# Optimization experiments

Measured on AMD Instinct MI355X. Metric: run time of the kernel, lower is better.

The kernel has to match this reference:

```python
"""Two layers of a conditioned hybrid causal decoder trunk.

Layer i uses token mixer (i mod 2): 0 -> LongNet-style mixture of causal dilated
sliding-window attentions (NoPE), 1 -> gated linear attention (GLA, chunked).
Every token mixer is followed by a gated ConvFFN channel mixer. Every sub-layer is
pre-RMSNorm + adaLN (shift, scale, gate from the per-sequence conditioning c),
with plain residual adds, and there is one final RMSNorm.

Inputs:  x (BATCH, SEQ, D_MODEL) float32, c (BATCH, D_MODEL) float32, plus weights.
Output:  (BATCH, SEQ, D_MODEL).
"""
import jax, jax.numpy as jnp
from jax import lax

D_MODEL = 1024
BATCH = 2
SEQ = 8192
DEPTH = 2

N_MIXERS = 2
EPS = 1e-6

DSW_PATTERNS = ((128, 1), (512, 4), (2048, 16))
DSW_GROUPS = len(DSW_PATTERNS)
DSW_HEADS = 16
DSW_HEAD_DIM = D_MODEL // DSW_HEADS
DSW_IN_DIM = 3 * DSW_GROUPS * DSW_HEADS * DSW_HEAD_DIM

GLA_HEADS = 4
GLA_DK = D_MODEL // 2
GLA_DV = D_MODEL
GLA_HK = GLA_DK // GLA_HEADS
GLA_HV = GLA_DV // GLA_HEADS
GLA_GATE_RANK = 16
GLA_TAU = 16.0
GLA_CHUNK = 64
GLA_SPLITS = (GLA_DK, 2 * GLA_DK, 2 * GLA_DK + GLA_DV, 2 * GLA_DK + GLA_DV + GLA_GATE_RANK)
GLA_IN_DIM = 2 * GLA_DK + 2 * GLA_DV + GLA_GATE_RANK

FFN_DIM = 2816
CONV_WIDTH = 3

N_ATTN_LAYERS = (DEPTH + 1) // N_MIXERS
N_GLA_LAYERS = DEPTH // N_MIXERS


def rms_norm(x, gain):
    xf = x.astype(jnp.float32)
    y = xf * lax.rsqrt(jnp.mean(xf * xf, axis=-1, keepdims=True) + EPS)
    return (y * gain.astype(jnp.float32)).astype(x.dtype)


def modulate(x, gain, shift, scale):
    return rms_norm(x, gain) * (1 + scale[:, None, :]) + shift[:, None, :]


def dilated_window_attention(q, k, v, window, dilation):
    """q,k,v: (B,S,H,E). Query t attends to keys t - j*dilation, j = 0..window//dilation.
    Keys are gathered by stride: positions are regrouped by residue mod dilation, where
    the pattern becomes a causal band of n_keys+1 keys; the band is covered by
    (previous block, current block) pairs of length n_keys.
    Returns normalised output (B,S,H,E) float32 and log softmax denominator (B,S,H)."""
    B, S, H, E = q.shape
    n_keys = window // dilation
    L = S // dilation
    nb = -(-L // n_keys)
    L_pad = nb * n_keys

    def to_blocks(t):
        t = t.reshape(B, L, dilation, H, E).transpose(0, 2, 1, 3, 4)
        t = jnp.pad(t, ((0, 0), (0, 0), (0, L_pad - L), (0, 0), (0, 0)))
        return t.reshape(B, dilation, nb, n_keys, H, E)

    def with_prev(t):
        prev = jnp.pad(t, ((0, 0), (0, 0), (1, 0), (0, 0), (0, 0), (0, 0)))[:, :, :-1]
        return jnp.concatenate([prev, t], axis=3)

    qb = to_blocks(q)
    kb = with_prev(to_blocks(k))
    vb = with_prev(to_blocks(v))

    s = jnp.einsum('brnqhe,brnkhe->brnhqk', qb, kb,
                   preferred_element_type=jnp.float32) * (E ** -0.5)
    qi = jnp.arange(n_keys)[:, None] + n_keys
    kj = jnp.arange(2 * n_keys)[None, :]
    dist = qi - kj
    band = (dist >= 0) & (dist <= n_keys)
    not_first = (jnp.arange(nb) > 0)[:, None, None]
    valid = band[None] & (not_first | (kj >= n_keys)[None])
    s = jnp.where(valid[:, None], s, -jnp.inf)

    m = jnp.max(s, axis=-1, keepdims=True)
    p = jnp.exp(s - m)
    denom = jnp.sum(p, axis=-1, keepdims=True)
    o = jnp.einsum('brnhqk,brnkhe->brnqhe', p / denom, vb.astype(jnp.float32))
    lse = jnp.swapaxes((m + jnp.log(denom))[..., 0], 3, 4)

    def from_blocks(t):
        t = t.reshape((B, dilation, L_pad) + t.shape[4:])[:, :, :L]
        t = jnp.swapaxes(t, 1, 2)
        return t.reshape((B, S) + t.shape[3:])

    return from_blocks(o), from_blocks(lse)


def dilated_mixture_attention(h, w_in, w_out):
    """Token mixer A. h: (B,S,D). One combined q/k/v projection partitioned over the
    three (window, dilation) head groups; head j of every group forms one mixture slot,
    combined by softmax denominators (LongNet); slots concatenated -> output projection."""
    B, S, _ = h.shape
    qkv = (h @ w_in).reshape(B, S, 3, DSW_GROUPS, DSW_HEADS, DSW_HEAD_DIM)
    outs, lses = [], []
    for g, (window, dilation) in enumerate(DSW_PATTERNS):
        o, lse = dilated_window_attention(qkv[:, :, 0, g], qkv[:, :, 1, g], qkv[:, :, 2, g],
                                          window, dilation)
        outs.append(o)
        lses.append(lse)
    weights = jax.nn.softmax(jnp.stack(lses, axis=0), axis=0)
    o = jnp.sum(weights[..., None] * jnp.stack(outs, axis=0), axis=0)
    return o.reshape(B, S, D_MODEL).astype(h.dtype) @ w_out


def gated_linear_attention(h, w_in, w_gate, b_gate, norm_gain, w_out):
    """Token mixer B (GLA). S_t = diag(a_t) S_{t-1} + k_t^T v_t, o_t = q_t S_t,
    a_t = sigmoid(x W1 W2 + b)^(1/tau); chunked: exact intra-chunk part plus
    inter-chunk recurrence over chunk states."""
    B, S, _ = h.shape
    f32 = jnp.float32
    q, k, v, g_low, r = jnp.split(h @ w_in, list(GLA_SPLITS), axis=-1)
    log_a = jax.nn.log_sigmoid((g_low @ w_gate + b_gate).astype(f32)) / GLA_TAU

    nc = S // GLA_CHUNK

    def chunks(t, hd):
        return t.astype(f32).reshape(B, nc, GLA_CHUNK, GLA_HEADS, hd)

    q = chunks(q, GLA_HK) * (GLA_HK ** -0.5)
    k = chunks(k, GLA_HK)
    v = chunks(v, GLA_HV)
    b = jnp.cumsum(chunks(log_a, GLA_HK), axis=2)
    b_last = b[:, :, -1:]
    q_dec = q * jnp.exp(b)
    k_dec = k * jnp.exp(-b)
    k_to_end = k * jnp.exp(b_last - b)

    causal = jnp.tril(jnp.ones((GLA_CHUNK, GLA_CHUNK), dtype=bool))
    att = jnp.where(causal, jnp.einsum('bnihk,bnjhk->bnhij', q_dec, k_dec), 0.0)
    o_intra = jnp.einsum('bnhij,bnjhv->bnihv', att, v)

    d_state = jnp.einsum('bnjhk,bnjhv->bnhkv', k_to_end, v)
    decay = jnp.exp(b_last[:, :, 0])

    def step(state, inp):
        dec, ds = inp
        return dec[..., None] * state + ds, state

    s0 = jnp.zeros((B, GLA_HEADS, GLA_HK, GLA_HV), f32)
    _, starts = lax.scan(step, s0, (jnp.moveaxis(decay, 1, 0), jnp.moveaxis(d_state, 1, 0)))
    starts = jnp.moveaxis(starts, 0, 1)
    o_inter = jnp.einsum('bnihk,bnhkv->bnihv', q_dec, starts)

    o = (o_intra + o_inter).reshape(B, S, GLA_HEADS, GLA_HV)
    o = rms_norm(o, norm_gain) * jax.nn.silu(r.astype(f32).reshape(B, S, GLA_HEADS, GLA_HV))
    return o.reshape(B, S, GLA_DV).astype(h.dtype) @ w_out


def conv_ffn(h, w_up, conv_w, conv_b, w_down):
    """Gated MLP: up-projection -> causal depthwise conv (width 3) on the activated
    branch -> SiLU gate times linear branch -> down-projection."""
    a, u = jnp.split(h @ w_up, 2, axis=-1)
    a = lax.conv_general_dilated(a, conv_w[:, None, :], window_strides=(1,),
                                 padding=[(CONV_WIDTH - 1, 0)],
                                 dimension_numbers=('NWC', 'WIO', 'NWC'),
                                 feature_group_count=FFN_DIM) + conv_b
    return (jax.nn.silu(a) * u) @ w_down


def setup_inputs(seed: int = 0) -> dict:
    key = jax.random.key(seed)
    ks = jax.random.split(key, 20)
    D, F = D_MODEL, FFN_DIM

    def nrm(k, shape, scale):
        return jax.random.normal(k, shape, jnp.float32) * scale

    return {
        "x": nrm(ks[0], (BATCH, SEQ, D), 1.0),
        "c": nrm(ks[1], (BATCH, D), 1.0),
        "w_ada": nrm(ks[2], (DEPTH, D, 6 * D), 0.5 * D ** -0.5),
        "b_ada": nrm(ks[3], (DEPTH, 6 * D), 0.01),
        "norm_mix": 1.0 + nrm(ks[4], (DEPTH, D), 0.01),
        "norm_ffn": 1.0 + nrm(ks[5], (DEPTH, D), 0.01),
        "attn_w_in": nrm(ks[6], (N_ATTN_LAYERS, D, DSW_IN_DIM), D ** -0.5),
        "attn_w_out": nrm(ks[7], (N_ATTN_LAYERS, D, D), D ** -0.5),
        "gla_w_in": nrm(ks[8], (N_GLA_LAYERS, D, GLA_IN_DIM), D ** -0.5),
        "gla_w_gate": nrm(ks[9], (N_GLA_LAYERS, GLA_GATE_RANK, GLA_DK), GLA_GATE_RANK ** -0.5),
        "gla_b_gate": nrm(ks[10], (N_GLA_LAYERS, GLA_DK), 0.01),
        "gla_norm": 1.0 + nrm(ks[11], (N_GLA_LAYERS, GLA_HV), 0.01),
        "gla_w_out": nrm(ks[12], (N_GLA_LAYERS, GLA_DV, D), GLA_DV ** -0.5),
        "ffn_w_up": nrm(ks[13], (DEPTH, D, 2 * F), D ** -0.5),
        "ffn_conv_w": nrm(ks[14], (DEPTH, CONV_WIDTH, F), CONV_WIDTH ** -0.5),
        "ffn_conv_b": nrm(ks[15], (DEPTH, F), 0.01),
        "ffn_w_down": nrm(ks[16], (DEPTH, F, D), F ** -0.5),
        "norm_final": 1.0 + nrm(ks[17], (D,), 0.01),
    }


def reference(x, c, w_ada, b_ada, norm_mix, norm_ffn, attn_w_in, attn_w_out,
              gla_w_in, gla_w_gate, gla_b_gate, gla_norm, gla_w_out,
              ffn_w_up, ffn_conv_w, ffn_conv_b, ffn_w_down, norm_final):
    cond = jax.nn.silu(c)
    for i in range(DEPTH):
        mod = cond @ w_ada[i] + b_ada[i]
        sh1, sc1, g1, sh2, sc2, g2 = jnp.split(mod, 6, axis=-1)
        h = modulate(x, norm_mix[i], sh1, sc1)
        j = i // N_MIXERS
        if i % N_MIXERS == 0:
            y = dilated_mixture_attention(h, attn_w_in[j], attn_w_out[j])
        else:
            y = gated_linear_attention(h, gla_w_in[j], gla_w_gate[j], gla_b_gate[j],
                                       gla_norm[j], gla_w_out[j])
        x = x + g1[:, None, :] * y
        h = modulate(x, norm_ffn[i], sh2, sc2)
        x = x + g2[:, None, :] * conv_ffn(h, ffn_w_up[i], ffn_conv_w[i], ffn_conv_b[i], ffn_w_down[i])
    return rms_norm(x, norm_final)
```

## Files before the change

### kernel.hip

```cpp
#include <hip/hip_runtime.h>
#include <hip/hip_cooperative_groups.h>
#include <cstdio>
#include <cstdint>
namespace cg = cooperative_groups;
#ifndef STAGE
#define STAGE 4
#endif
namespace pg8 {
#define PG8_LAS __attribute__((address_space(3)))
typedef unsigned short bf16_t;
typedef short bf16x8 __attribute__((ext_vector_type(8)));
typedef float f32x4 __attribute__((ext_vector_type(4)));
typedef unsigned u32x4 __attribute__((ext_vector_type(4)));
constexpr int BM = 256, BK = 64, HALF = 128, HTB = HALF * BK * 2  , STAGE_BYTES = 8 * HTB, NXCD = 8, WGM = 8;

__host__ __device__ __forceinline__ int lds_byte(int r, int c) { const int st = (r >> 4) * 2 + (c >> 5), rr = r & 15, cc = c & 31, ob = rr * 64 + cc * 2; return st * 1024 + (ob ^ (((ob >> 9) & 1) << 5)); }
__host__ __device__ __forceinline__ void stage_rc(int b, int& R, int& C) { const int st = b / 1024, sb = b % 1024, swz = sb ^ (((sb >> 9) & 1) << 5); R = (st >> 1) * 16 + swz / 64; C = (st & 1) * 32 + (swz % 64) / 2; }
__host__ __device__ __forceinline__ int perm32(int rho) { const int n = rho >> 4, i = rho & 15; return 8 * (i >> 2) + 4 * n + (i & 3); }

struct Unit { int pm, pn; };
struct Gemm { const bf16_t* A; const bf16_t* Bt; int M, N, K; int dil, L;
    __device__ __forceinline__ size_t a_off(int pm) const { const int n0 = pm * 256; return (size_t)((n0 / L) + dil * (n0 % L)) * (size_t)K * 2; } };

struct StaticOrder {
// ... 42 lines not shown
        if (u.pn < 8) store_rm_bf16(acc, u.pn < 4 ? Q : Kb, 1024, row0, col0);
        else store_tr_bf16(acc, VT, 8192, row0, col0);
    }
};
struct EpiGla {
    static constexpr bool PERM = true, AFTER_DRAIN = false;
    bf16_t* Q; bf16_t* Kb; bf16_t* VT; bf16_t* R; float* GL;
    __device__ __forceinline__ void operator()(const f32x4 (&acc)[2][2][4][2], const Unit& u, int wr, int wc, int fr, int fq) const {
        const int row0 = u.pm * BM + wr * 64 + fr, cw = wc * 32 + 8 * fq;
        if (u.pn < 2) store_rm_bf16(acc, Q, 512, row0, u.pn * BM + cw);
        else if (u.pn < 4) store_rm_bf16(acc, Kb, 512, row0, (u.pn - 2) * BM + cw);
        else if (u.pn < 8) store_tr_bf16(acc, VT, 16384, row0, (u.pn - 4) * BM + cw);
        else if (u.pn < 12) store_rm_bf16(acc, R, 1024, row0, (u.pn - 8) * BM + cw);
        else if (wc == 0 && fq < 2) {
#pragma unroll
            for (int ai = 0; ai < 2; ++ai)
#pragma unroll
                for (int m = 0; m < 4; ++m) { float* gp = GL + (size_t)(row0 + ai * HALF + m * 16) * 16 + 8 * fq;
                    *(f32x4*)gp = acc[ai][0][m][0]; *(f32x4*)(gp + 4) = acc[ai][0][m][1]; }
        }
    }
};
struct EpiUp {
    static constexpr bool PERM = true, AFTER_DRAIN = false;
    bf16_t* Ab; bf16_t* Ub;
    __device__ __forceinline__ void operator()(const f32x4 (&acc)[2][2][4][2], const Unit& u, int wr, int wc, int fr, int fq) const {
        const int row0 = u.pm * BM + wr * 64 + fr, cw = wc * 32 + 8 * fq;
        if (u.pn < 11) store_rm_bf16(acc, Ab, 2816, row0, u.pn * BM + cw); else store_rm_bf16(acc, Ub, 2816, row0, (u.pn - 11) * BM + cw);
    }
};
struct EpiRes {
    static constexpr bool PERM = false, AFTER_DRAIN = false;
    const float* base; float* out; const float* gate;
    __device__ __forceinline__ void operator()(const f32x4 (&acc)[2][2][4][2], const Unit& u, int wr, int wc, int fr, int fq) const {
        const int row0 = u.pm * BM + wr * 64 + fr, col0 = u.pn * BM + wc * 32 + 4 * fq;
        const float* gp = gate + (size_t)((u.pm * BM) >> 13) * 6144 + col0;
        f32x4 gv[2][2];
#pragma unroll
        for (int bj = 0; bj < 2; ++bj)
#pragma unroll
            for (int n = 0; n < 2; ++n) gv[bj][n] = *(const f32x4*)(gp + bj * HALF + n * 16);
#pragma unroll
        for (int ai = 0; ai < 2; ++ai)
#pragma unroll
            for (int m = 0; m < 4; ++m) { const size_t off = (size_t)(row0 + ai * HALF + m * 16) * 1024 + col0;
#pragma unroll
                for (int bj = 0; bj < 2; ++bj)
#pragma unroll
                    for (int n = 0; n < 2; ++n) { const f32x4 bs = *(const f32x4*)(base + off + bj * HALF + n * 16);
                        *(f32x4*)(out + off + bj * HALF + n * 16) = bs + gv[bj][n] * acc[ai][bj][m][n]; } }
    }
};
template <class Epi, class Sched, bool ALIGN_EPI = false, bool SP2 = false>
__device__ __forceinline__ void gemm_phase(PG8_LAS unsigned char* lds, const Gemm g, const Sched& S, const Epi& E) {
    const int tid = threadIdx.x, wid = __builtin_amdgcn_readfirstlane(tid >> 6), lane = tid & 63, wr = wid >> 2, wc = wid & 3, fr = lane & 15, fq = lane >> 4;
    const int K = g.K, nt = K / BK, lda = g.dil * K;
    unsigned voffA[2], voffB[2];
#pragma unroll
    for (int i = 0; i < 2; ++i) { int R, C; stage_rc(tid * 16 + i * 8192, R, C); const int Rb = Epi::PERM ? ((R & ~31) + perm32(R & 31)) : R;
        voffA[i] = (unsigned)(R * lda + C) * 2u; voffB[i] = (unsigned)(Rb * K + C) * 2u; }
    const size_t kstep = (size_t)(BK * 2);
     const size_t hstepA = (size_t)HALF * lda * 2, hstepB = (size_t)HALF * K * 2;
    const size_t tstepB = 2 * hstepB;
    const unsigned ldsw = (unsigned)wid * 1024u;
    const int aoff = lds_byte(wr * 64 + fr, fq * 8), boff = lds_byte(wc * 32 + fr, fq * 8);
#define PG8_SA(b, h) (((b) * 2 + (h)) * HTB)
#define PG8_SB(b, h) ((4 + (b) * 2 + (h)) * HTB)
#define PG8_STAGE(bufoff, gbase, voff) do { _Pragma("unroll") for (int _i = 0; _i < 2; ++_i) \
        __builtin_amdgcn_global_load_lds((const unsigned*)((const char*)(gbase) + (voff)[_i]), (PG8_LAS unsigned*)(lds + (bufoff) + ldsw + _i * 8192), 16, 0, 0); } while (0)
#define PG8_LDA(dst, b, h) do { _Pragma("unroll") for (int m = 0; m < 4; ++m) _Pragma("unroll") for (int k = 0; k < 2; ++k) dst[m][k] = *(const PG8_LAS bf16x8*)(lds + PG8_SA(b, h) + aoff + m * 2048 + k * 1024); } while (0)
#define PG8_LDB(dst, b, h) do { _Pragma("unroll") for (int n = 0; n < 2; ++n) _Pragma("unroll") for (int k = 0; k < 2; ++k) dst[n][k] = *(const PG8_LAS bf16x8*)(lds + PG8_SB(b, h) + boff + n * 2048 + k * 1024); } while (0)
#define PG8_MMA(ai, bj, At, Bt) do { __builtin_amdgcn_s_setprio(1); _Pragma("unroll") for (int m = 0; m < 4; ++m) _Pragma("unroll") for (int n = 0; n < 2; ++n) _Pragma("unroll") for (int k = 0; k < 2; ++k) \
        acc[ai][bj][m][n] = __builtin_amdgcn_mfma_f32_16x16x32_bf16(Bt[n][k], At[m][k], acc[ai][bj][m][n], 0, 0, 0); __builtin_amdgcn_s_setprio(0); } while (0)
#define PG8_WAIT_V(n) asm volatile("s_waitcnt vmcnt(" #n ")" ::: "memory")
#define PG8_WAIT_L(n) asm volatile("s_waitcnt lgkmcnt(" #n ")" ::: "memory")
#define PG8_BAR __builtin_amdgcn_s_barrier()
#define PG8_SCHED __builtin_amdgcn_sched_barrier(0)
    Unit cur, nxt; int ui = 0;
    if (!S.next(0, cur)) return;
    f32x4 acc[2][2][4][2];
#pragma unroll
    for (int a = 0; a < 2; ++a)
#pragma unroll
        for (int b = 0; b < 2; ++b)
#pragma unroll
            for (int m = 0; m < 4; ++m)
#pragma unroll
                for (int n = 0; n < 2; ++n) acc[a][b][m][n] = (f32x4){0.f, 0.f, 0.f, 0.f};
    bf16x8 At[4][2], B0[2][2], B1[2][2];
    const char* cA = (const char*)g.A + g.a_off(cur.pm); const char* cB = (const char*)g.Bt + (size_t)cur.pn * tstepB;
    S.a_ready(cur);
    if constexpr (SP2) {
        PG8_STAGE(PG8_SB(0, 0), cB, voffB); PG8_STAGE(PG8_SB(0, 1), cB + hstepB, voffB); PG8_STAGE(PG8_SA(0, 0), cA, voffA); PG8_STAGE(PG8_SA(0, 1), cA + hstepA, voffA);
        if (wr == 1) PG8_BAR;
        PG8_WAIT_V(2); PG8_BAR;
        PG8_STAGE(PG8_SB(1, 0), cB + kstep, voffB); PG8_STAGE(PG8_SA(1, 0), cA + kstep, voffA); PG8_STAGE(PG8_SB(1, 1), cB + hstepB + kstep, voffB);
        PG8_WAIT_V(6); PG8_BAR;
    } else {
        PG8_STAGE(PG8_SB(0, 0), cB, voffB); PG8_STAGE(PG8_SA(0, 0), cA, voffA); PG8_STAGE(PG8_SB(0, 1), cB + hstepB, voffB); PG8_STAGE(PG8_SA(0, 1), cA + hstepA, voffA);
        if (wr == 1) PG8_BAR;
        PG8_WAIT_V(4); PG8_BAR;
        PG8_STAGE(PG8_SB(1, 0), cB + kstep, voffB); PG8_STAGE(PG8_SA(1, 0), cA + kstep, voffA); PG8_STAGE(PG8_SB(1, 1), cB + hstepB + kstep, voffB);
        PG8_WAIT_V(6); PG8_BAR;
    }
    for (;;) {
        const bool has_next = S.next(ui + 1, nxt);
        const char* nA = has_next ? (const char*)g.A + g.a_off(nxt.pm) : cA; const char* nB = has_next ? (const char*)g.Bt + (size_t)nxt.pn * tstepB : cB;
        for (int t = 0; t < nt; t += 2) {
// ... 36 lines not shown
#pragma unroll
        for (int a = 0; a < 2; ++a)
#pragma unroll
            for (int b = 0; b < 2; ++b)
#pragma unroll
                for (int m = 0; m < 4; ++m)
#pragma unroll
                    for (int n = 0; n < 2; ++n) acc[a][b][m][n] = (f32x4){0.f, 0.f, 0.f, 0.f};
        cur = nxt; cA = nA; cB = nB; ++ui;
        if constexpr (ALIGN_EPI) { if (wr == 1) PG8_BAR; }
    }
    PG8_WAIT_V(0);
    if constexpr (!ALIGN_EPI) { if (wr == 0) PG8_BAR; }
    PG8_BAR;
    if constexpr (Epi::AFTER_DRAIN) { E.fused(acc, cur, wr, wc, fr, fq, lds, wid, lane); S.done(cur); }
#undef PG8_SA
#undef PG8_SB
#undef PG8_STAGE
#undef PG8_LDA
#undef PG8_LDB
#undef PG8_MMA
#undef PG8_WAIT_V
#undef PG8_WAIT_L
#undef PG8_BAR
#undef PG8_SCHED
}
}
#define LAS __attribute__((address_space(3)))
typedef unsigned short bf16;
typedef short bf16x8 __attribute__((ext_vector_type(8)));
typedef float f32x4 __attribute__((ext_vector_type(4)));
typedef float f32x2 __attribute__((ext_vector_type(2)));
typedef float f32x16 __attribute__((ext_vector_type(16)));
typedef unsigned u32x4 __attribute__((ext_vector_type(4)));
typedef unsigned u32x2 __attribute__((ext_vector_type(2)));
#define MFMA32(a, b, c) __builtin_amdgcn_mfma_f32_32x32x16_bf16((a), (b), (c), 0, 0, 0)

constexpr int NWAVES = 8, NTHR = 512;
constexpr int SEQ = 8192, DM = 1024, MROWS = 16384, FF = 2816;
constexpr float EPS = 1e-6f;
constexpr size_t MiB = 1u << 20;
constexpr size_t WS_MOD = 0;
constexpr size_t WS_W = 1 * MiB;
constexpr size_t W_IN = WS_W, W_OUT = WS_W + 18 * MiB, W_UP = WS_W + 20 * MiB, W_DOWN = WS_W + 31 * MiB;
constexpr size_t WS_XN = 38 * MiB;
constexpr size_t WS_BIG = 70 * MiB;
constexpr size_t A_Q = WS_BIG, A_K = WS_BIG + 48 * MiB, A_VT = WS_BIG + 96 * MiB, A_LSE = WS_BIG + 144 * MiB;
constexpr size_t F_A = WS_BIG, F_U = WS_BIG + 88 * MiB;
constexpr size_t G_Q = WS_BIG, G_K = WS_BIG + 16 * MiB, G_R = WS_BIG + 32 * MiB, G_VT = WS_BIG + 64 * MiB, G_GL = WS_BIG + 96 * MiB, G_DEC = WS_BIG + 97 * MiB, G_ST = WS_BIG + 98 * MiB;
constexpr size_t WS_END = 256 * MiB;
static_assert(G_ST + 64 * MiB <= WS_END && F_U + 88 * MiB <= WS_END && A_LSE + 2 * MiB <= WS_END, "ws map");
constexpr int LDS_BYTES = 147456;

__device__ __forceinline__ float wave_sum(float v) {
#pragma unroll
    for (int o = 1; o < 64; o <<= 1) v += __shfl_xor(v, o);
    return v;
}
__device__ __forceinline__ unsigned pkbf(float lo, float hi) { return pg8::cvt_pk_bf16(lo, hi); }
__device__ __forceinline__ float bflo(unsigned w) { return __uint_as_float(w << 16); }
__device__ __forceinline__ float bfhi(unsigned w) { return __uint_as_float(w & 0xffff0000u); }
__device__ __forceinline__ float silu_f(float x) { return x / (1.0f + __expf(-x)); }
__device__ __forceinline__ int crow(int r, int hi) { return (r & 3) + 8 * (r >> 2) + 4 * hi; }
__device__ __forceinline__ bf16x8 pack8(const f32x16& x, int s) {
    u32x4 p; p.x = pkbf(x[8 * s], x[8 * s + 1]); p.y = pkbf(x[8 * s + 2], x[8 * s + 3]); p.z = pkbf(x[8 * s + 4], x[8 * s + 5]); p.w = pkbf(x[8 * s + 6], x[8 * s + 7]);
    return __builtin_bit_cast(bf16x8, p);
}
__device__ __forceinline__ bf16x8 ld2x8(const bf16* p) {
    const u32x2 a = *(const u32x2*)p, b = *(const u32x2*)(p + 8); u32x4 r; r.x = a.x; r.y = a.y; r.z = b.x; r.w = b.y; return __builtin_bit_cast(bf16x8, r);
}

__device__ __forceinline__ int remap_col(int mode, int n) {
    if (mode == 1) { const int blk = n >> 10, rest = n & 1023, which = blk / 3, g = blk - which * 3; return g * 3072 + which * 1024 + rest; }
    if (mode == 2) { return n < 2048 ? n : (n < 2064 ? 3072 + (n - 2048) : n - 16); }
    return n;
}
__device__ __forceinline__ void transpose_item(const float* W, int K, int N, bf16* WT, int mode, LAS float* scr, int item, int lane) {
    const int nblk = (N + 31) / 32, kb = item / nblk, nb = item % nblk, k0 = 64 * kb, n0 = 32 * nb;
    const int ncol = n0 + (lane & 31); const bool ok = ncol < N;
#pragma unroll 8
    for (int i = 0; i < 32; ++i) { const int kk = 2 * i + (lane >> 5); scr[kk * 33 + (lane & 31)] = ok ? W[(size_t)(k0 + kk) * N + ncol] : 0.f; }
    asm volatile("s_waitcnt lgkmcnt(0)" ::: "memory");
    const int c = lane & 7;
#pragma unroll
    for (int j = 0; j < 4; ++j) { const int n = (lane >> 3) + 8 * j; const LAS float* s = scr + (8 * c) * 33 + n;
        u32x4 o; o.x = pkbf(s[0 * 33], s[1 * 33]); o.y = pkbf(s[2 * 33], s[3 * 33]); o.z = pkbf(s[4 * 33], s[5 * 33]); o.w = pkbf(s[6 * 33], s[7 * 33]);
        if (n0 + n < N) *(u32x4*)(WT + (size_t)remap_col(mode, n0 + n) * K + k0 + 8 * c) = o; }
    asm volatile("s_waitcnt lgkmcnt(0)" ::: "memory");
}
__device__ __forceinline__ void modulate_phase(const float* xin, bf16* xn, const float* gain, const float* shift, const float* scale  , int gw, int ngw, int lane) {
    for (int b = 0; b < 2; ++b) {
        f32x4 A[4], B[4];
#pragma unroll
        for (int j = 0; j < 4; ++j) { const int c = 256 * j + 4 * lane; const f32x4 g = *(const f32x4*)(gain + c), sc = *(const f32x4*)(scale + b * 6144 + c); A[j] = g * (1.0f + sc); B[j] = *(const f32x4*)(shift + b * 6144 + c); }
        for (int m = gw; m < SEQ; m += ngw) {
            const size_t row = (size_t)b * SEQ + m; const f32x4* xr = (const f32x4*)(xin + row * DM) + lane;
            f32x4 v[4]; float s = 0.f;
#pragma unroll
            for (int j = 0; j < 4; ++j) { v[j] = xr[64 * j]; s += (v[j].x * v[j].x + v[j].y * v[j].y) + (v[j].z * v[j].z + v[j].w * v[j].w); }
            const float rs = 1.0f / sqrtf(wave_sum(s) * (1.0f / DM) + EPS);
            u32x2* o8 = (u32x2*)(xn + row * DM) + lane;
#pragma unroll
            for (int j = 0; j < 4; ++j) { const f32x4 y = v[j] * rs * A[j] + B[j]; u32x2 w; w.x = pkbf(y.x, y.y); w.y = pkbf(y.z, y.w); o8[64 * j] = w; }
        }
    }
}
__device__ __forceinline__ void final_norm_phase(const float* xin, float* out, const float* gain, int gw, int ngw, int lane) {
    f32x4 A[4];
#pragma unroll
    for (int j = 0; j < 4; ++j) A[j] = *(const f32x4*)(gain + 256 * j + 4 * lane);
    for (int m = gw; m < MROWS; m += ngw) {
        const f32x4* xr = (const f32x4*)(xin + (size_t)m * DM) + lane; f32x4 v[4]; float s = 0.f;
#pragma unroll
        for (int j = 0; j < 4; ++j) { v[j] = xr[64 * j]; s += (v[j].x * v[j].x + v[j].y * v[j].y) + (v[j].z * v[j].z + v[j].w * v[j].w); }
        const float rs = 1.0f / sqrtf(wave_sum(s) * (1.0f / DM) + EPS);
        f32x4* o = (f32x4*)(out + (size_t)m * DM) + lane;
#pragma unroll
        for (int j = 0; j < 4; ++j) o[64 * j] = v[j] * rs * A[j];
    }
}

__device__ __forceinline__ void attn_phase(bf16* Qg, const bf16* Kg, const bf16* VT, float* LSE, int gw, int ngw, int lane) {
    const int q = lane & 31, hi = lane >> 5;
    for (int u = gw; u < 3 * 16 * 256; u += ngw) {
        const int qt = u & 255, h = (u >> 8) & 15, g = u >> 12;
        const int L = (g == 0) ? 8192 : (g == 1 ? 2048 : 512);
        const int n0 = 32 * qt, m0 = n0 & (L - 1);
        const int kt_lo = (m0 >= 128) ? 0 : ((128 - m0) >> 5);
        bf16* Qp = Qg + ((size_t)g * 8192 + n0 + q) * 1024 + h * 64;
        bf16x8 qf[4];
#pragma unroll
        for (int s = 0; s < 4; ++s) qf[s] = *(const bf16x8*)(Qp + 16 * s + 8 * hi);
        f32x16 S[5];
#pragma unroll
        for (int kt = 0; kt < 5; ++kt) {
            f32x16 acc;
#pragma unroll
            for (int r = 0; r < 16; ++r) acc[r] = 0.f;
            if (kt >= kt_lo) {
                const bf16* Kp = Kg + ((size_t)g * 8192 + (n0 - 128 + 32 * kt) + q) * 1024 + h * 64 + 8 * hi;
#pragma unroll
                for (int s = 0; s < 4; ++s) { const bf16x8 kf = *(const bf16x8*)(Kp + 16 * s); acc = MFMA32(kf, qf[s], acc); }
            }
#pragma unroll
            for (int r = 0; r < 16; ++r) {
                const int kk = crow(r, hi);
                bool valid = kt >= kt_lo;
                if (kt == 0) valid = valid && (kk >= q);
                if (kt == 4) valid = valid && (kk <= q);
                acc[r] = valid ? acc[r] : -1e30f;
            }
            S[kt] = acc;
        }
        float mx = -1e30f;
#pragma unroll
        for (int kt = 0; kt < 5; ++kt)
#pragma unroll
            for (int r = 0; r < 16; ++r) mx = fmaxf(mx, S[kt][r]);
        mx = fmaxf(mx, __shfl_xor(mx, 32));
        const float c2 = 0.125f * 1.4426950408889634f;
        float l = 0.f;
#pragma unroll
        for (int kt = 0; kt < 5; ++kt)
#pragma unroll
            for (int r = 0; r < 16; ++r) { const float p = exp2f((S[kt][r] - mx) * c2); S[kt][r] = p; l += p; }
        l += __shfl_xor(l, 32);
        f32x16 O[2];
#pragma unroll
        for (int r = 0; r < 16; ++r) { O[0][r] = 0.f; O[1][r] = 0.f; }
#pragma unroll
        for (int kt = 0; kt < 5; ++kt) {
            if (kt >= kt_lo) {
#pragma unroll
                for (int jj = 0; jj < 2; ++jj) {
                    const bf16x8 pf = pack8(S[kt], jj);
#pragma unroll
                    for (int et = 0; et < 2; ++et) {
                        const bf16* Vp = VT + ((size_t)g * 1024 + h * 64 + 32 * et + q) * 8192 + (n0 - 128 + 32 * kt) + 16 * jj + 4 * hi;
                        O[et] = MFMA32(ld2x8(Vp), pf, O[et]);
                    }
                }
            }
        }
        const float inv = 1.0f / l;
#pragma unroll
        for (int et = 0; et < 2; ++et)
#pragma unroll
            for (int rg = 0; rg < 4; ++rg) { u32x2 w; w.x = pkbf(O[et][4 * rg] * inv, O[et][4 * rg + 1] * inv); w.y = pkbf(O[et][4 * rg + 2] * inv, O[et][4 * rg + 3] * inv);
                *(u32x2*)(Qp + 32 * et + 8 * rg + 4 * hi) = w; }
        if (hi == 0) LSE[((size_t)g * 8192 + n0 + q) * 16 + h] = mx * 0.125f + __logf(l);
    }
}
__device__ __forceinline__ void combine_phase(const bf16* Qg, const float* LSE, bf16* O  , int gtid, int nthr) {
    for (int i = gtid; i < 8192 * 128; i += nthr) {
        const int t = i >> 7, ch = i & 127, head = ch >> 3;
        int np[3]; np[0] = t; np[1] = (t & 3) * 2048 + (t >> 2); np[2] = (t & 15) * 512 + (t >> 4);
        float ls[3];
#pragma unroll
        for (int g = 0; g < 3; ++g) ls[g] = LSE[((size_t)g * 8192 + np[g]) * 16 + head];
        const float mx = fmaxf(ls[0], fmaxf(ls[1], ls[2]));
        float w[3]; float sw = 0.f;
#pragma unroll
        for (int g = 0; g < 3; ++g) { w[g] = __expf(ls[g] - mx); sw += w[g]; }
        const float isw = 1.0f / sw;
        float acc[8];
#pragma unroll
        for (int e = 0; e < 8; ++e) acc[e] = 0.f;
#pragma unroll
        for (int g = 0; g < 3; ++g) { const u32x4 v = *(const u32x4*)(Qg + ((size_t)g * 8192 + np[g]) * 1024 + 8 * ch); const float wg = w[g] * isw;
            acc[0] += wg * bflo(v.x); acc[1] += wg * bfhi(v.x); acc[2] += wg * bflo(v.y); acc[3] += wg * bfhi(v.y);
            acc[4] += wg * bflo(v.z); acc[5] += wg * bfhi(v.z); acc[6] += wg * bflo(v.w); acc[7] += wg * bfhi(v.w); }
        u32x4 o; o.x = pkbf(acc[0], acc[1]); o.y = pkbf(acc[2], acc[3]); o.z = pkbf(acc[4], acc[5]); o.w = pkbf(acc[6], acc[7]);
        *(u32x4*)(O + (size_t)t * 1024 + 8 * ch) = o;
    }
}

__device__ __forceinline__ void convgate_phase(const bf16* Ab, bf16* Ub, const float* cw, const float* cb, int gtid, int nthr) {
    for (int it = gtid; it < 512 * 352; it += nthr) {
        const int rb = it / 352, ch = it - rb * 352, col = ch * 8, row0 = rb * 32;
        float w0[8], w1[8], w2[8], bb[8], a2[8], a1[8];
#pragma unroll
        for (int e = 0; e < 8; ++e) { w0[e] = cw[col + e]; w1[e] = cw[FF + col + e]; w2[e] = cw[2 * FF + col + e]; bb[e] = cb[col + e]; a2[e] = 0.f; a1[e] = 0.f; }
        if ((row0 & (SEQ - 1)) != 0) {
            const u32x4 p2 = *(const u32x4*)(Ab + (size_t)(row0 - 2) * FF + col), p1 = *(const u32x4*)(Ab + (size_t)(row0 - 1) * FF + col);
            a2[0] = bflo(p2.x); a2[1] = bfhi(p2.x); a2[2] = bflo(p2.y); a2[3] = bfhi(p2.y); a2[4] = bflo(p2.z); a2[5] = bfhi(p2.z); a2[6] = bflo(p2.w); a2[7] = bfhi(p2.w);
            a1[0] = bflo(p1.x); a1[1] = bfhi(p1.x); a1[2] = bflo(p1.y); a1[3] = bfhi(p1.y); a1[4] = bflo(p1.z); a1[5] = bfhi(p1.z); a1[6] = bflo(p1.w); a1[7] = bfhi(p1.w);
        }
#pragma unroll 4
        for (int r = 0; r < 32; ++r) {
            const size_t off = (size_t)(row0 + r) * FF + col;
            const u32x4 pa = *(const u32x4*)(Ab + off), pu = *(const u32x4*)(Ub + off);
            float a[8], uu[8], o[8];
            a[0] = bflo(pa.x); a[1] = bfhi(pa.x); a[2] = bflo(pa.y); a[3] = bfhi(pa.y); a[4] = bflo(pa.z); a[5] = bfhi(pa.z); a[6] = bflo(pa.w); a[7] = bfhi(pa.w);
            uu[0] = bflo(pu.x); uu[1] = bfhi(pu.x); uu[2] = bflo(pu.y); uu[3] = bfhi(pu.y); uu[4] = bflo(pu.z); uu[5] = bfhi(pu.z); uu[6] = bflo(pu.w); uu[7] = bfhi(pu.w);
#pragma unroll
            for (int e = 0; e < 8; ++e) { const float y = w0[e] * a2[e] + w1[e] * a1[e] + w2[e] * a[e] + bb[e]; o[e] = silu_f(y) * uu[e]; a2[e] = a1[e]; a1[e] = a[e]; }
            u32x4 w; w.x = pkbf(o[0], o[1]); w.y = pkbf(o[2], o[3]); w.z = pkbf(o[4], o[5]); w.w = pkbf(o[6], o[7]);
            *(u32x4*)(Ub + off) = w;
        }
    }
}
__device__ __forceinline__ void gla_g3_phase(LAS unsigned char* lds, bf16* Qb, bf16* Kb, const bf16* VT, const float* GL, const float* w_gate, const float* b_gate, float* DEC, bf16* ST, int G) {
    LAS float* Bc = (LAS float*)lds;
    LAS float* SEG = (LAS float*)(lds + 32768);
// ... 68 lines not shown
    }
}
__device__ __forceinline__ void gla_g5_phase(LAS unsigned char* lds, const bf16* Qb, const bf16* Kb, const bf16* VT, const bf16* Rb, const bf16* ST, const float* gain, bf16* O, int G) {
    LAS float* red = (LAS float*)lds;
    const int tid = threadIdx.x, lane = tid & 63, wave = tid >> 6, hi = lane >> 5, l31 = lane & 31;
    const int it = wave & 1, vp = wave >> 1;
    for (int item = blockIdx.x; item < 1024; item += G) {
        const int h = item & 3, c = (item >> 2) & 127, b = item >> 9; const size_t t0 = (size_t)b * SEQ + 64 * c;
        bf16x8 qf[8];
        const bf16* Qp = Qb + (t0 + 32 * it + l31) * 512 + h * 128 + 8 * hi;
#pragma unroll
        for (int s = 0; s < 8; ++s) qf[s] = *(const bf16x8*)(Qp + 16 * s);
        f32x16 AT[2];
#pragma unroll
        for (int jt = 0; jt < 2; ++jt) {
            f32x16 acc;
#pragma unroll
            for (int r = 0; r < 16; ++r) acc[r] = 0.f;
            if (jt <= it) {
                const bf16* Kp = Kb + (t0 + 32 * jt + l31) * 512 + h * 128 + 8 * hi;
#pragma unroll
                for (int s = 0; s < 8; ++s) { const bf16x8 kf = *(const bf16x8*)(Kp + 16 * s); acc = MFMA32(kf, qf[s], acc); }
                if (jt == it) {
#pragma unroll
                    for (int r = 0; r < 16; ++r) acc[r] = (crow(r, hi) <= l31) ? acc[r] : 0.f;
                }
            }
            AT[jt] = acc;
        }
        f32x16 Oa[2];
#pragma unroll
        for (int vt = 0; vt < 2; ++vt) {
            f32x16 acc;
#pragma unroll
            for (int r = 0; r < 16; ++r) acc[r] = 0.f;
            const int vcol = 32 * (2 * vp + vt) + l31;
#pragma unroll
            for (int jt = 0; jt < 2; ++jt) {
                if (jt <= it) {
#pragma unroll
                    for (int jj = 0; jj < 2; ++jj) { const bf16* Vp = VT + (size_t)(h * 256 + vcol) * MROWS + t0 + 32 * jt + 16 * jj + 4 * hi; acc = MFMA32(ld2x8(Vp), pack8(AT[jt], jj), acc); }
                }
            }
            const bf16* Sp = ST + ((size_t)item * 256 + vcol) * 128 + 8 * hi;
#pragma unroll
            for (int s = 0; s < 8; ++s) { const bf16x8 sf = *(const bf16x8*)(Sp + 16 * s); acc = MFMA32(sf, qf[s], acc); }
            Oa[vt] = acc;
        }
        float ss = 0.f;
#pragma unroll
        for (int vt = 0; vt < 2; ++vt)
#pragma unroll
            for (int r = 0; r < 16; ++r) ss += Oa[vt][r] * Oa[vt][r];
        ss += __shfl_xor(ss, 32);
        if (hi == 0) red[vp * 64 + 32 * it + l31] = ss;
        __syncthreads();
        const float tot = (red[32 * it + l31] + red[64 + 32 * it + l31]) + (red[128 + 32 * it + l31] + red[192 + 32 * it + l31]);
        const float rs = 1.0f / sqrtf(tot * (1.0f / 256.0f) + EPS);
        const size_t row = t0 + 32 * it + l31;
#pragma unroll
        for (int vt = 0; vt < 2; ++vt)
#pragma unroll
            for (int rg = 0; rg < 4; ++rg) { const int vb = 32 * (2 * vp + vt) + 8 * rg + 4 * hi;
                const f32x4 gn = *(const f32x4*)(gain + vb); const u32x2 rr = *(const u32x2*)(Rb + row * 1024 + h * 256 + vb);
                const float o0 = Oa[vt][4 * rg] * rs * gn.x * silu_f(bflo(rr.x)), o1 = Oa[vt][4 * rg + 1] * rs * gn.y * silu_f(bfhi(rr.x));
                const float o2 = Oa[vt][4 * rg + 2] * rs * gn.z * silu_f(bflo(rr.y)), o3 = Oa[vt][4 * rg + 3] * rs * gn.w * silu_f(bfhi(rr.y));
                u32x2 w; w.x = pkbf(o0, o1); w.y = pkbf(o2, o3); *(u32x2*)(O + row * 1024 + h * 256 + vb) = w; }
        __syncthreads();
    }
}

struct Params {
    const float *x, *c, *w_ada, *b_ada, *norm_mix, *norm_ffn, *attn_w_in, *attn_w_out, *gla_w_in, *gla_w_gate, *gla_b_gate, *gla_norm, *gla_w_out,
                *ffn_w_up, *ffn_conv_w, *ffn_conv_b, *ffn_w_down, *norm_final;
    float* out; unsigned char* ws;
};

typedef const __attribute__((address_space(4))) Params* kparams_t;
__device__ __forceinline__ kparams_t kp() { kparams_t q = (kparams_t)__builtin_amdgcn_kernarg_segment_ptr(); asm volatile("" : "+s"(q)); return q; }
#define PHASE_IDX int z_; asm volatile("s_mov_b32 %0, 0" : "=s"(z_)); const int tid = (int)threadIdx.x + z_, lane = tid & 63, wave = __builtin_amdgcn_readfirstlane(tid >> 6); \
    const int G = gridDim.x, bid = (int)blockIdx.x + z_, gw = bid * NWAVES + wave, ngw = G * NWAVES, gtid = bid * NTHR + tid, nthr = G * NTHR; \
    unsigned char* ws = kp()->ws; (void)lane; (void)gw; (void)ngw; (void)gtid; (void)nthr; (void)ws;
#define GSYNC() do { asm volatile("s_waitcnt vmcnt(0) lgkmcnt(0)" ::: "memory"); cg::this_grid().sync(); asm volatile("" ::: "memory"); } while (0)
#define LDSP ((LAS unsigned char*)lds_raw)

template <class Epi>
__device__ __forceinline__ void run_gemm(LAS unsigned char* lds, const bf16* A, const bf16* Bt, int M, int N, int K, int dil, int L, int rot, const Epi& E) {
    pg8::Gemm g{A, Bt, M, N, K, dil, L}; pg8::StaticOrder S; const int G = gridDim.x; S.init(M, N, G, (int)((blockIdx.x + rot) % G));
    pg8::gemm_phase<Epi, pg8::StaticOrder, true, true>((PG8_LAS unsigned char*)lds, g, S, E);
}

#define FFN_BLOCK(layer) do { \
    { PHASE_IDX; const float* ml = (const float*)(ws + WS_MOD) + (size_t)(layer) * 2 * 6144; \
      modulate_phase(kp()->out, (bf16*)(ws + WS_XN), kp()->norm_ffn + (layer) * DM, ml + 3 * 1024, ml + 4 * 1024, gw, ngw, lane); } \
    GSYNC(); \
    { unsigned char* ws = kp()->ws; pg8::EpiUp E{(bf16*)(ws + F_A), (bf16*)(ws + F_U)}; run_gemm(LDSP, (const bf16*)(ws + WS_XN), (const bf16*)(ws + W_UP), MROWS, 2 * FF, DM, 1, MROWS, 0, E); } \
    GSYNC(); \
    { PHASE_IDX; convgate_phase((const bf16*)(ws + F_A), (bf16*)(ws + F_U), kp()->ffn_conv_w + (size_t)(layer) * 3 * FF, kp()->ffn_conv_b + (size_t)(layer) * FF, gtid, nthr); } \
    GSYNC(); \
    { unsigned char* ws = kp()->ws; float* o = kp()->out; pg8::EpiRes E{o, o, (const float*)(ws + WS_MOD) + (size_t)(layer) * 2 * 6144 + 5 * 1024}; \
      run_gemm(LDSP, (const bf16*)(ws + F_U), (const bf16*)(ws + W_DOWN), MROWS, DM, FF, 1, MROWS, 0, E); } \
    GSYNC(); } while (0)

__global__ void __launch_bounds__(NTHR, 2) fwd_kernel(Params p_unused) {
    extern __shared__ __attribute__((aligned(16))) unsigned char lds_raw[];
    {
        PHASE_IDX;
        LAS unsigned char* lds = LDSP;
        float* mod = (float*)(ws + WS_MOD);
        LAS float* scr = (LAS float*)(lds + wave * 16384);
        LAS float* red = (LAS float*)(lds + 131072);
        const float* cvec = kp()->c; const float* b_ada = kp()->b_ada;
        for (int it = bid; it < 192; it += G) {
            const int layer = it / 96, ch = it % 96, n = ch * 64 + lane;
            const float* W = kp()->w_ada + (size_t)layer * 1024 * 6144;
            float a0 = 0.f, a1 = 0.f;
#pragma unroll 8
            for (int kk = 0; kk < 128; ++kk) { const int k = wave * 128 + kk; const float wv = W[(size_t)k * 6144 + n]; a0 += silu_f(cvec[k]) * wv; a1 += silu_f(cvec[1024 + k]) * wv; }
            red[(wave * 2 + 0) * 64 + lane] = a0; red[(wave * 2 + 1) * 64 + lane] = a1;
            __syncthreads();
            if (wave == 0) { float t0 = b_ada[layer * 6144 + n], t1 = t0;
                for (int w = 0; w < 8; ++w) { t0 += red[(w * 2) * 64 + lane]; t1 += red[(w * 2 + 1) * 64 + lane]; }
                mod[(size_t)(layer * 2 + 0) * 6144 + n] = t0; mod[(size_t)(layer * 2 + 1) * 6144 + n] = t1; }
            __syncthreads();
        }
        constexpr int I_IN = 16 * 288, I_O = 16 * 32, I_UP = 16 * 176, I_DN = 44 * 32;
        for (int it = gw; it < I_IN + I_O + I_UP + I_DN; it += ngw) {
            int r = it;
            if (r < I_IN) { transpose_item(kp()->attn_w_in, 1024, 9216, (bf16*)(ws + W_IN), 1, scr, r, lane); continue; } r -= I_IN;
            if (r < I_O) { transpose_item(kp()->attn_w_out, 1024, 1024, (bf16*)(ws + W_OUT), 0, scr, r, lane); continue; } r -= I_O;
            if (r < I_UP) { transpose_item(kp()->ffn_w_up, 1024, 2 * FF, (bf16*)(ws + W_UP), 0, scr, r, lane); continue; } r -= I_UP;
            transpose_item(kp()->ffn_w_down, FF, 1024, (bf16*)(ws + W_DOWN), 0, scr, r, lane);
        }
    }
    GSYNC();
#if STAGE >= 1
    { PHASE_IDX; const float* mod = (const float*)(ws + WS_MOD); modulate_phase(kp()->x, (bf16*)(ws + WS_XN), kp()->norm_mix, mod + 0 * 1024, mod + 1 * 1024, gw, ngw, lane); }
    GSYNC();
    for (int b = 0; b < 2; ++b) {
        for (int g = 0; g < 3; ++g) {
            unsigned char* ws = kp()->ws;
            const int dil = (g == 0) ? 1 : (g == 1 ? 4 : 16);
            pg8::EpiAttn E{(bf16*)(ws + A_Q) + (size_t)g * 8192 * 1024, (bf16*)(ws + A_K) + (size_t)g * 8192 * 1024, (bf16*)(ws + A_VT) + (size_t)g * 8192 * 1024};
            run_gemm(LDSP, (const bf16*)(ws + WS_XN) + (size_t)b * SEQ * DM, (const bf16*)(ws + W_IN) + (size_t)g * 3072 * 1024, SEQ, 3072, DM, dil, SEQ / dil, g * 128, E);
        }
        GSYNC();
        { PHASE_IDX; attn_phase((bf16*)(ws + A_Q), (const bf16*)(ws + A_K), (const bf16*)(ws + A_VT), (float*)(ws + A_LSE), gw, ngw, lane); }
        GSYNC();
        { PHASE_IDX; combine_phase((const bf16*)(ws + A_Q), (const float*)(ws + A_LSE), (bf16*)(ws + WS_XN) + (size_t)b * SEQ * DM, gtid, nthr); }
        GSYNC();
    }
    { unsigned char* ws = kp()->ws; pg8::EpiRes E{kp()->x, kp()->out, (const float*)(ws + WS_MOD) + 2 * 1024}; run_gemm(LDSP, (const bf16*)(ws + WS_XN), (const bf16*)(ws + W_OUT), MROWS, DM, DM, 1, MROWS, 0, E); }
    GSYNC();
#endif
#if STAGE >= 2
    FFN_BLOCK(0);
#endif
#if STAGE >= 3
    {
        {
            PHASE_IDX;
            const float* ml = (const float*)(ws + WS_MOD) + (size_t)2 * 6144;
            modulate_phase(kp()->out, (bf16*)(ws + WS_XN), kp()->norm_mix + DM, ml + 0 * 1024, ml + 1 * 1024, gw, ngw, lane);
            LAS float* scr = (LAS float*)(LDSP + wave * 16384);
            constexpr int I_IN = 16 * 97, I_O = 16 * 32, I_UP = 16 * 176, I_DN = 44 * 32;
            for (int it = gw; it < I_IN + I_O + I_UP + I_DN; it += ngw) {
                int r = it;
                if (r < I_IN) { transpose_item(kp()->gla_w_in, 1024, 3088, (bf16*)(ws + W_IN), 2, scr, r, lane); continue; } r -= I_IN;
                if (r < I_O) { transpose_item(kp()->gla_w_out, 1024, 1024, (bf16*)(ws + W_OUT), 0, scr, r, lane); continue; } r -= I_O;
                if (r < I_UP) { transpose_item(kp()->ffn_w_up + (size_t)1024 * 2 * FF, 1024, 2 * FF, (bf16*)(ws + W_UP), 0, scr, r, lane); continue; } r -= I_UP;
                transpose_item(kp()->ffn_w_down + (size_t)FF * 1024, FF, 1024, (bf16*)(ws + W_DOWN), 0, scr, r, lane);
            }
            for (int i = gtid; i < 240 * 1024 / 8; i += nthr) ((u32x4*)(ws + W_IN + (size_t)3088 * 1024 * 2))[i] = (u32x4){0u, 0u, 0u, 0u};
        }
        GSYNC();
        { unsigned char* ws = kp()->ws; pg8::EpiGla E{(bf16*)(ws + G_Q), (bf16*)(ws + G_K), (bf16*)(ws + G_VT), (bf16*)(ws + G_R), (float*)(ws + G_GL)};
          run_gemm(LDSP, (const bf16*)(ws + WS_XN), (const bf16*)(ws + W_IN), MROWS, 3328, DM, 1, MROWS, 0, E); }
        GSYNC();
        { PHASE_IDX; gla_g3_phase(LDSP, (bf16*)(ws + G_Q), (bf16*)(ws + G_K), (const bf16*)(ws + G_VT), (const float*)(ws + G_GL), kp()->gla_w_gate, kp()->gla_b_gate, (float*)(ws + G_DEC), (bf16*)(ws + G_ST), G); }
        GSYNC();
        { PHASE_IDX; gla_scan_phase((bf16*)(ws + G_ST), (const float*)(ws + G_DEC), gtid, nthr); }
        GSYNC();
        { PHASE_IDX; gla_g5_phase(LDSP, (const bf16*)(ws + G_Q), (const bf16*)(ws + G_K), (const bf16*)(ws + G_VT), (const bf16*)(ws + G_R), (const bf16*)(ws + G_ST), kp()->gla_norm, (bf16*)(ws + WS_XN), G); }
        GSYNC();
        { unsigned char* ws = kp()->ws; float* o = kp()->out; pg8::EpiRes E{o, o, (const float*)(ws + WS_MOD) + (size_t)2 * 6144 + 2 * 1024}; run_gemm(LDSP, (const bf16*)(ws + WS_XN), (const bf16*)(ws + W_OUT), MROWS, DM, DM, 1, MROWS, 0, E); }
        GSYNC();
    }
#endif
#if STAGE >= 4
    FFN_BLOCK(1);
#endif
    { PHASE_IDX;
#if STAGE >= 1
      final_norm_phase(kp()->out, kp()->out, kp()->norm_final, gw, ngw, lane);
#else
      final_norm_phase(kp()->x, kp()->out, kp()->norm_final, gw, ngw, lane);
#endif
    }
}

// ... 22 lines not shown
```

Before: 2.439 ms.

## Stage attention K/V tiles in LDS per workgroup for shared reuse across waves

The dilated-window attention phase now assigns one 256-query block per workgroup instead of one 32-query tile per wave. Each workgroup cooperatively loads the overlapping K and V window (384 keys) into padded LDS, and its eight waves read their K/V fragments from there rather than each re-fetching overlapping rows from global memory. Cross-lane reductions switch from shfl_xor to permlane32_swap and ds_bpermute, and the GEMM thread index is passed through an opaque zero so its address computation stays separate. In exchange, every block pays two __syncthreads, and the coarser work units can leave the grid less evenly loaded.

```diff
diff --git a/kernel.hip b/kernel.hip
--- a/kernel.hip
+++ b/kernel.hip
@@ -118,8 +118,8 @@
     }
 };
 template <class Epi, class Sched, bool ALIGN_EPI = false, bool SP2 = false>
-__device__ __forceinline__ void gemm_phase(PG8_LAS unsigned char* lds, const Gemm g, const Sched& S, const Epi& E) {
-    const int tid = threadIdx.x, wid = __builtin_amdgcn_readfirstlane(tid >> 6), lane = tid & 63, wr = wid >> 2, wc = wid & 3, fr = lane & 15, fq = lane >> 4;
+__device__ __forceinline__ void gemm_phase(PG8_LAS unsigned char* lds, const Gemm g, const Sched& S, const Epi& E, const int tid_in) {
+    const int tid = tid_in, wid = __builtin_amdgcn_readfirstlane(tid >> 6), lane = tid & 63, wr = wid >> 2, wc = wid & 3, fr = lane & 15, fq = lane >> 4;
     const int K = g.K, nt = K / BK, lda = g.dil * K;
     unsigned voffA[2], voffB[2];
 #pragma unroll
@@ -262,11 +262,13 @@
 static_assert(G_ST + 64 * MiB <= WS_END && F_U + 88 * MiB <= WS_END && A_LSE + 2 * MiB <= WS_END, "ws map");
 constexpr int LDS_BYTES = 147456;
 
-__device__ __forceinline__ float wave_sum(float v) {
-#pragma unroll
-    for (int o = 1; o < 64; o <<= 1) v += __shfl_xor(v, o);
+__device__ __forceinline__ float wave_sum(float v, int lane) {
+#pragma unroll
+    for (int o = 1; o < 64; o <<= 1) v += __int_as_float(__builtin_amdgcn_ds_bpermute((lane ^ o) << 2, __float_as_int(v)));
     return v;
 }
+__device__ __forceinline__ float xor32_max(float v) { auto rr = __builtin_amdgcn_permlane32_swap(__float_as_uint(v), __float_as_uint(v), false, false); return fmaxf(__uint_as_float(rr[0]), __uint_as_float(rr[1])); }
+__device__ __forceinline__ float xor32_sum(float v) { auto rr = __builtin_amdgcn_permlane32_swap(__float_as_uint(v), __float_as_uint(v), false, false); return __uint_as_float(rr[0]) + __uint_as_float(rr[1]); }
 __device__ __forceinline__ unsigned pkbf(float lo, float hi) { return pg8::cvt_pk_bf16(lo, hi); }
 __device__ __forceinline__ float bflo(unsigned w) { return __uint_as_float(w << 16); }
 __device__ __forceinline__ float bfhi(unsigned w) { return __uint_as_float(w & 0xffff0000u); }
@@ -308,7 +310,7 @@
             f32x4 v[4]; float s = 0.f;
 #pragma unroll
             for (int j = 0; j < 4; ++j) { v[j] = xr[64 * j]; s += (v[j].x * v[j].x + v[j].y * v[j].y) + (v[j].z * v[j].z + v[j].w * v[j].w); }
-            const float rs = 1.0f / sqrtf(wave_sum(s) * (1.0f / DM) + EPS);
+            const float rs = 1.0f / sqrtf(wave_sum(s, lane) * (1.0f / DM) + EPS);
             u32x2* o8 = (u32x2*)(xn + row * DM) + lane;
 #pragma unroll
             for (int j = 0; j < 4; ++j) { const f32x4 y = v[j] * rs * A[j] + B[j]; u32x2 w; w.x = pkbf(y.x, y.y); w.y = pkbf(y.z, y.w); o8[64 * j] = w; }
@@ -323,24 +325,41 @@
         const f32x4* xr = (const f32x4*)(xin + (size_t)m * DM) + lane; f32x4 v[4]; float s = 0.f;
 #pragma unroll
         for (int j = 0; j < 4; ++j) { v[j] = xr[64 * j]; s += (v[j].x * v[j].x + v[j].y * v[j].y) + (v[j].z * v[j].z + v[j].w * v[j].w); }
-        const float rs = 1.0f / sqrtf(wave_sum(s) * (1.0f / DM) + EPS);
+        const float rs = 1.0f / sqrtf(wave_sum(s, lane) * (1.0f / DM) + EPS);
         f32x4* o = (f32x4*)(out + (size_t)m * DM) + lane;
 #pragma unroll
         for (int j = 0; j < 4; ++j) o[64 * j] = v[j] * rs * A[j];
     }
 }
 
-__device__ __forceinline__ void attn_phase(bf16* Qg, const bf16* Kg, const bf16* VT, float* LSE, int gw, int ngw, int lane) {
-    const int q = lane & 31, hi = lane >> 5;
-    for (int u = gw; u < 3 * 16 * 256; u += ngw) {
-        const int qt = u & 255, h = (u >> 8) & 15, g = u >> 12;
+__device__ __forceinline__ void attn_phase(LAS unsigned char* lds, bf16* Qg, const bf16* Kg, const bf16* VT, float* LSE, int tid, int bid) {
+    const int lane = tid & 63, wave = __builtin_amdgcn_readfirstlane(tid >> 6), q = lane & 31, hi = lane >> 5;
+    LAS unsigned char* Ks = lds;
+    LAS unsigned char* Vs = lds + 55296;
+    const int G = gridDim.x;
+    u32x4 kreg[6], vreg[6];
+#define ATT_LOAD(bu_) do { const int qb_ = (bu_) & 31, h_ = ((bu_) >> 5) & 15, g_ = (bu_) >> 9; const int L_ = (g_ == 0) ? 8192 : (g_ == 1 ? 2048 : 512); \
+        const int n0b_ = 256 * qb_; const bool first_ = (n0b_ & (L_ - 1)) == 0; \
+        const bf16* Kb_ = Kg + ((size_t)g_ * 8192 + n0b_ - 128) * 1024 + h_ * 64; const bf16* Vb_ = VT + ((size_t)g_ * 1024 + h_ * 64) * 8192 + (n0b_ - 128); \
+        _Pragma("unroll") for (int i_ = 0; i_ < 6; ++i_) { const int idx_ = tid + 512 * i_; const int row_ = idx_ >> 3, ch_ = idx_ & 7, e_ = idx_ / 48, cv_ = idx_ - e_ * 48; \
+            if (!first_ || row_ >= 128) kreg[i_] = *(const u32x4*)(Kb_ + (size_t)row_ * 1024 + ch_ * 8); \
+            if (!first_ || cv_ >= 16) vreg[i_] = *(const u32x4*)(Vb_ + (size_t)e_ * 8192 + cv_ * 8); } } while (0)
+    for (int bu = bid; bu < 1536; bu += G) {
+        asm volatile("" : "+v"(tid));
+        ATT_LOAD(bu);
+        const int qb = bu & 31, h = (bu >> 5) & 15, g = bu >> 9;
         const int L = (g == 0) ? 8192 : (g == 1 ? 2048 : 512);
-        const int n0 = 32 * qt, m0 = n0 & (L - 1);
+        const int n0 = 256 * qb + 32 * wave, m0 = n0 & (L - 1);
         const int kt_lo = (m0 >= 128) ? 0 : ((128 - m0) >> 5);
         bf16* Qp = Qg + ((size_t)g * 8192 + n0 + q) * 1024 + h * 64;
         bf16x8 qf[4];
 #pragma unroll
         for (int s = 0; s < 4; ++s) qf[s] = *(const bf16x8*)(Qp + 16 * s + 8 * hi);
+        __syncthreads();
+#pragma unroll
+        for (int i = 0; i < 6; ++i) { const int idx = tid + 512 * i; const int row = idx >> 3, ch = idx & 7, e = idx / 48, cv = idx - e * 48;
+            *(LAS u32x4*)(Ks + row * 144 + ch * 16) = kreg[i]; *(LAS u32x4*)(Vs + e * 784 + cv * 16) = vreg[i]; }
+        __syncthreads();
         f32x16 S[5];
 #pragma unroll
         for (int kt = 0; kt < 5; ++kt) {
@@ -348,9 +367,9 @@
 #pragma unroll
             for (int r = 0; r < 16; ++r) acc[r] = 0.f;
             if (kt >= kt_lo) {
-                const bf16* Kp = Kg + ((size_t)g * 8192 + (n0 - 128 + 32 * kt) + q) * 1024 + h * 64 + 8 * hi;
-#pragma unroll
-                for (int s = 0; s < 4; ++s) { const bf16x8 kf = *(const bf16x8*)(Kp + 16 * s); acc = MFMA32(kf, qf[s], acc); }
+                const LAS unsigned char* Kp = Ks + (32 * wave + 32 * kt + q) * 144 + 16 * hi;
+#pragma unroll
+                for (int s = 0; s < 4; ++s) { const bf16x8 kf = *(const LAS bf16x8*)(Kp + 32 * s); acc = MFMA32(kf, qf[s], acc); }
             }
 #pragma unroll
             for (int r = 0; r < 16; ++r) {
@@ -367,14 +386,14 @@
         for (int kt = 0; kt < 5; ++kt)
 #pragma unroll
             for (int r = 0; r < 16; ++r) mx = fmaxf(mx, S[kt][r]);
-        mx = fmaxf(mx, __shfl_xor(mx, 32));
+        mx = xor32_max(mx);
         const float c2 = 0.125f * 1.4426950408889634f;
         float l = 0.f;
 #pragma unroll
         for (int kt = 0; kt < 5; ++kt)
 #pragma unroll
             for (int r = 0; r < 16; ++r) { const float p = exp2f((S[kt][r] - mx) * c2); S[kt][r] = p; l += p; }
-        l += __shfl_xor(l, 32);
+        l = xor32_sum(l);
         f32x16 O[2];
 #pragma unroll
         for (int r = 0; r < 16; ++r) { O[0][r] = 0.f; O[1][r] = 0.f; }
@@ -386,8 +405,9 @@
                     const bf16x8 pf = pack8(S[kt], jj);
 #pragma unroll
                     for (int et = 0; et < 2; ++et) {
-                        const bf16* Vp = VT + ((size_t)g * 1024 + h * 64 + 32 * et + q) * 8192 + (n0 - 128 + 32 * kt) + 16 * jj + 4 * hi;
-                        O[et] = MFMA32(ld2x8(Vp), pf, O[et]);
+                        const LAS unsigned char* Vp = Vs + (32 * et + q) * 784 + (32 * wave + 32 * kt + 16 * jj + 4 * hi) * 2;
+                        const u32x2 a = *(const LAS u32x2*)Vp, b = *(const LAS u32x2*)(Vp + 16); u32x4 vv; vv.x = a.x; vv.y = a.y; vv.z = b.x; vv.w = b.y;
+                        O[et] = MFMA32(__builtin_bit_cast(bf16x8, vv), pf, O[et]);
                     }
                 }
             }
@@ -400,6 +420,7 @@
                 *(u32x2*)(Qp + 32 * et + 8 * rg + 4 * hi) = w; }
         if (hi == 0) LSE[((size_t)g * 8192 + n0 + q) * 16 + h] = mx * 0.125f + __logf(l);
     }
+#undef ATT_LOAD
 }
 __device__ __forceinline__ void combine_phase(const bf16* Qg, const float* LSE, bf16* O  , int gtid, int nthr) {
     for (int i = gtid; i < 8192 * 128; i += nthr) {
@@ -574,7 +595,7 @@
         for (int vt = 0; vt < 2; ++vt)
 #pragma unroll
             for (int r = 0; r < 16; ++r) ss += Oa[vt][r] * Oa[vt][r];
-        ss += __shfl_xor(ss, 32);
+        ss = xor32_sum(ss);
         if (hi == 0) red[vp * 64 + 32 * it + l31] = ss;
         __syncthreads();
         const float tot = (red[32 * it + l31] + red[64 + 32 * it + l31]) + (red[128 + 32 * it + l31] + red[192 + 32 * it + l31]);
@@ -609,7 +630,8 @@
 template <class Epi>
 __device__ __forceinline__ void run_gemm(LAS unsigned char* lds, const bf16* A, const bf16* Bt, int M, int N, int K, int dil, int L, int rot, const Epi& E) {
     pg8::Gemm g{A, Bt, M, N, K, dil, L}; pg8::StaticOrder S; const int G = gridDim.x; S.init(M, N, G, (int)((blockIdx.x + rot) % G));
-    pg8::gemm_phase<Epi, pg8::StaticOrder, true, true>((PG8_LAS unsigned char*)lds, g, S, E);
+    int z_; asm volatile("s_mov_b32 %0, 0" : "=s"(z_));
+    pg8::gemm_phase<Epi, pg8::StaticOrder, true, true>((PG8_LAS unsigned char*)lds, g, S, E, (int)threadIdx.x + z_);
 }
 
 #define FFN_BLOCK(layer) do { \
@@ -667,7 +689,7 @@
             run_gemm(LDSP, (const bf16*)(ws + WS_XN) + (size_t)b * SEQ * DM, (const bf16*)(ws + W_IN) + (size_t)g * 3072 * 1024, SEQ, 3072, DM, dil, SEQ / dil, g * 128, E);
         }
         GSYNC();
-        { PHASE_IDX; attn_phase((bf16*)(ws + A_Q), (const bf16*)(ws + A_K), (const bf16*)(ws + A_VT), (float*)(ws + A_LSE), gw, ngw, lane); }
+        { PHASE_IDX; attn_phase(LDSP, (bf16*)(ws + A_Q), (const bf16*)(ws + A_K), (const bf16*)(ws + A_VT), (float*)(ws + A_LSE), tid, bid); }
         GSYNC();
         { PHASE_IDX; combine_phase((const bf16*)(ws + A_Q), (const float*)(ws + A_LSE), (bf16*)(ws + WS_XN) + (size_t)b * SEQ * DM, gtid, nthr); }
         GSYNC();
```

Result: faster. 2.338 ms (-4.2%).
